# Performance work log

Hardware: AMD Instinct MI355X
Metric: run time of the kernel (lower is better)

## Reference

```python
"""Hybrid chunk-causal streaming-encoder trunk.

DEPTH layers, each one pre-RMSNorm mixer sub-layer with a residual add. The
normalised input goes through ONE combined input projection whose columns are
partitioned among three parallel branches:
  A) forgetting attention (FoX): softmax attention with a data-dependent
     cumulative log-forget-gate bias, per-frame causal, no rotary;
  B) Mamba-2 SSD: grouped B/C, causal depthwise conv on x|B|C, chunked scan,
     D skip, gated grouped RMSNorm with SiLU(z);
  C) differential attention: (softmax1 - lambda * softmax2) V with learned
     lambda, per-head RMSNorm, partial rotary (first quarter of head dims),
     block-causal chunk mask.
A and C carry their own SiLU gate path (Mamba-block widening); B uses its z.
Each branch is projected to D_MODEL, the three are merged by per-channel
sigmoid gates computed from the normalised input, then one output projection.
A final RMSNorm follows the last layer.

Input  x: (BATCH, SEQ, D_MODEL) float32
Output  : (BATCH, SEQ, D_MODEL)
"""
import math
import jax
import jax.numpy as jnp
from jax import lax
import numpy as np

D_MODEL = 1024
BATCH = 16
SEQ = 2048
DEPTH = 2

CHUNK = 64
Q_BLOCK = 128
N_BRANCH = 3
BRANCH_W = D_MODEL
EPS = 1e-6

FOX_HD = 64
FOX_HEADS = BRANCH_W // FOX_HD

SSM_HD = 64
SSM_HEADS = BRANCH_W // SSM_HD
SSM_W = SSM_HEADS * SSM_HD
SSM_GROUPS = 4
SSM_STATE = 128
SSM_CONV_K = 4
SSM_CONV_DIM = SSM_W + 2 * SSM_GROUPS * SSM_STATE

DIFF_HD = 64
DIFF_HEADS = BRANCH_W // (2 * DIFF_HD)
DIFF_QK_W = DIFF_HEADS * 2 * DIFF_HD
DIFF_V_W = DIFF_HEADS * 2 * DIFF_HD
ROPE_THETA = 500000.0
ROT_DIM = DIFF_HD // 4

SPLIT_SIZES = (
    BRANCH_W, BRANCH_W, BRANCH_W, FOX_HEADS, BRANCH_W,
    SSM_W, SSM_CONV_DIM, SSM_HEADS,
    DIFF_QK_W, DIFF_QK_W, DIFF_V_W, DIFF_V_W,
    N_BRANCH * D_MODEL,
)
N_IN = sum(SPLIT_SIZES)


def rmsnorm(x, w):
    x32 = x.astype(jnp.float32)
    y = x32 * lax.rsqrt(jnp.mean(x32 * x32, axis=-1, keepdims=True) + EPS)
    return (y * w.astype(jnp.float32)).astype(x.dtype)


def partial_rope(x, cos, sin):
    half = ROT_DIM // 2
    x1 = x[..., :half]
    x2 = x[..., half:ROT_DIM]
    rest = x[..., ROT_DIM:]
    rot = jnp.concatenate([x1 * cos - x2 * sin, x2 * cos + x1 * sin], axis=-1)
    return jnp.concatenate([rot.astype(x.dtype), rest], axis=-1)


def causal_depthwise_conv(u, w, b):
    y = lax.conv_general_dilated(
        u, w[:, None, :].astype(u.dtype), window_strides=(1,),
        padding=[(SSM_CONV_K - 1, 0)], dimension_numbers=('NWC', 'WIO', 'NWC'),
        feature_group_count=u.shape[-1])
    return y + b


def forgetting_attention(q, k, v, log_f):
    L = q.shape[2]
    F = jnp.cumsum(log_f, axis=-1)
    scale = q.shape[-1] ** -0.5
    outs = []
    for i in range(L // Q_BLOCK):
        q0, q1 = i * Q_BLOCK, (i + 1) * Q_BLOCK
        s = jnp.einsum('bhqd,bhkd->bhqk', q[:, :, q0:q1], k[:, :, :q1]).astype(jnp.float32) * scale
        s = s + F[:, :, q0:q1, None] - F[:, :, None, :q1]
        tq = jnp.arange(q0, q1)[:, None]
        tk = jnp.arange(q1)[None, :]
        s = jnp.where(tk <= tq, s, -jnp.inf)
        p = jax.nn.softmax(s, axis=-1).astype(v.dtype)
        outs.append(jnp.einsum('bhqk,bhkd->bhqd', p, v[:, :, :q1]))
    return jnp.concatenate(outs, axis=2)


def differential_attention(q, k, v, lam):
    L = q.shape[3]
    scale = q.shape[-1] ** -0.5
    outs = []
    for i in range(L // Q_BLOCK):
        q0, q1 = i * Q_BLOCK, (i + 1) * Q_BLOCK
        s = jnp.einsum('bhcqd,bhckd->bhcqk', q[:, :, :, q0:q1], k[:, :, :, :q1]).astype(jnp.float32) * scale
        cq = (jnp.arange(q0, q1) // CHUNK)[:, None]
        ck = (jnp.arange(q1) // CHUNK)[None, :]
        s = jnp.where(ck <= cq, s, -jnp.inf)
        p = jax.nn.softmax(s, axis=-1)
        a = (p[:, :, 0] - lam * p[:, :, 1]).astype(v.dtype)
        outs.append(jnp.einsum('bhqk,bhkd->bhqd', a, v[:, :, :q1]))
    return jnp.concatenate(outs, axis=2)


def ssd_scan(x, dt, a, b, c):
    bsz, L, H, P = x.shape
    G, N = b.shape[-2], b.shape[-1]
    nc = L // CHUNK
    hg = H // G
    x = x.reshape(bsz, nc, CHUNK, G, hg, P)
    dt = dt.reshape(bsz, nc, CHUNK, G, hg)
    b = b.reshape(bsz, nc, CHUNK, G, N)
    c = c.reshape(bsz, nc, CHUNK, G, N)
    xdt = x * dt[..., None].astype(x.dtype)
    a_cs = jnp.cumsum(dt * a.reshape(G, hg), axis=2)
    seg = a_cs[:, :, :, None] - a_cs[:, :, None, :]
    tril = jnp.tril(jnp.ones((CHUNK, CHUNK), dtype=bool))[:, :, None, None]
    decay = jnp.exp(jnp.where(tril, seg, -jnp.inf))
    cb = jnp.einsum('bclgn,bcsgn->bclsg', c, b)
    y_diag = jnp.einsum('bclsg,bclsgh,bcsghp->bclghp', cb, decay, xdt)
    decay_states = jnp.exp(a_cs[:, :, -1:] - a_cs)
    states = jnp.einsum('bcsgn,bcsgh,bcsghp->bcghpn', b, decay_states, xdt)
    chunk_decay = jnp.exp(a_cs[:, :, -1])

    def step(h, inp):
        st, dec = inp
        h_new = h * dec[..., None, None] + st
        return h_new, h

    init = jnp.zeros((bsz, G, hg, P, N), dtype=states.dtype)
    _, prev = lax.scan(step, init, (states.swapaxes(0, 1), chunk_decay.swapaxes(0, 1)))
    prev = prev.swapaxes(0, 1)
    y_off = jnp.einsum('bclgn,bcghpn,bclgh->bclghp', c, prev, jnp.exp(a_cs))
    return (y_diag + y_off).reshape(bsz, L, H, P)


def hybrid_layer(x, layer, norm_w, w_in, b_forget, conv_w, conv_b, dt_bias, a_log,
                 d_skip, ssm_norm_w, diff_lambda, subln_w, w_branch, w_out, cos, sin):
    bsz, L, _ = x.shape
    h = rmsnorm(x, norm_w)
    proj = jnp.einsum('bld,de->ble', h, w_in)
    split_points = np.cumsum(SPLIT_SIZES)[:-1].tolist()
    (fq, fk, fv, ff, fg, sz, sxbc, sdt, dq, dk, dv, dg, mg) = jnp.split(proj, split_points, axis=-1)

    def heads(t, n, d):
        return t.reshape(bsz, L, n, d).transpose(0, 2, 1, 3)
    log_f = jax.nn.log_sigmoid((ff + b_forget).astype(jnp.float32)).transpose(0, 2, 1)
    o_a = forgetting_attention(heads(fq, FOX_HEADS, FOX_HD), heads(fk, FOX_HEADS, FOX_HD),
                               heads(fv, FOX_HEADS, FOX_HD), log_f)
    y_a = o_a.transpose(0, 2, 1, 3).reshape(bsz, L, BRANCH_W) * jax.nn.silu(fg)

    xbc = jax.nn.silu(causal_depthwise_conv(sxbc, conv_w, conv_b))
    gn = SSM_GROUPS * SSM_STATE
    xs, bs, cs = jnp.split(xbc, [SSM_W, SSM_W + gn], axis=-1)
    dt = jax.nn.softplus((sdt + dt_bias).astype(jnp.float32))
    a = -jnp.exp(a_log.astype(jnp.float32))
    xh = xs.reshape(bsz, L, SSM_HEADS, SSM_HD)
    y = ssd_scan(xh, dt, a, bs.reshape(bsz, L, SSM_GROUPS, SSM_STATE),
                 cs.reshape(bsz, L, SSM_GROUPS, SSM_STATE))
    y = (y + xh * d_skip[:, None]).reshape(bsz, L, SSM_W)
    yg = (y * jax.nn.silu(sz)).reshape(bsz, L, SSM_GROUPS, SSM_W // SSM_GROUPS)
    y_b = rmsnorm(yg, jnp.ones((SSM_W // SSM_GROUPS,), jnp.float32)).reshape(bsz, L, SSM_W) * ssm_norm_w

    q = partial_rope(dq.reshape(bsz, L, DIFF_HEADS, 2, DIFF_HD), cos, sin).transpose(0, 2, 3, 1, 4)
    k = partial_rope(dk.reshape(bsz, L, DIFF_HEADS, 2, DIFF_HD), cos, sin).transpose(0, 2, 3, 1, 4)
    v = heads(dv, DIFF_HEADS, 2 * DIFF_HD)
    lam_init = 0.8 - 0.6 * math.exp(-0.3 * layer)
    lp = diff_lambda.astype(jnp.float32)
    lam = jnp.exp(jnp.sum(lp[0] * lp[1])) - jnp.exp(jnp.sum(lp[2] * lp[3])) + lam_init
    o_c = differential_attention(q, k, v, lam)
    o_c = rmsnorm(o_c, subln_w) * (1.0 - lam_init)
    y_c = o_c.transpose(0, 2, 1, 3).reshape(bsz, L, DIFF_V_W) * jax.nn.silu(dg)

    gates = jax.nn.sigmoid(mg).reshape(bsz, L, N_BRANCH, D_MODEL)
    branches = jnp.stack([y_a, y_b, y_c], axis=2)
    proj_br = jnp.einsum('blnw,nwd->blnd', branches, w_branch)
    merged = jnp.sum(gates * proj_br, axis=2)
    return x + jnp.einsum('bld,de->ble', merged, w_out)


def setup_inputs(seed: int = 0) -> dict:
    key = jax.random.key(seed)
    ks = jax.random.split(key, 16)
    f32 = jnp.float32
    x = jax.random.normal(ks[0], (BATCH, SEQ, D_MODEL), f32)
    norm_w = 1.0 + 0.02 * jax.random.normal(ks[1], (DEPTH, D_MODEL), f32)
    w_in = jax.random.normal(ks[2], (DEPTH, D_MODEL, N_IN), f32) * D_MODEL ** -0.5
    b_forget = jax.random.uniform(ks[3], (DEPTH, FOX_HEADS), f32, minval=1.0, maxval=4.0)
    conv_w = jax.random.normal(ks[4], (DEPTH, SSM_CONV_K, SSM_CONV_DIM), f32) * SSM_CONV_K ** -0.5
    conv_b = 0.01 * jax.random.normal(ks[5], (DEPTH, SSM_CONV_DIM), f32)
    dt0 = jnp.exp(jax.random.uniform(ks[6], (DEPTH, SSM_HEADS), f32,
                                     minval=math.log(1e-3), maxval=math.log(1e-1)))
    dt_bias = dt0 + jnp.log(-jnp.expm1(-dt0))
    a_log = jnp.log(jax.random.uniform(ks[7], (DEPTH, SSM_HEADS), f32, minval=1.0, maxval=16.0))
    d_skip = 1.0 + 0.02 * jax.random.normal(ks[8], (DEPTH, SSM_HEADS), f32)
    ssm_norm_w = 1.0 + 0.02 * jax.random.normal(ks[9], (DEPTH, SSM_W), f32)
    diff_lambda = 0.1 * jax.random.normal(ks[10], (DEPTH, 4, DIFF_HD), f32)
    subln_w = 1.0 + 0.02 * jax.random.normal(ks[11], (DEPTH, 2 * DIFF_HD), f32)
    w_branch = jax.random.normal(ks[12], (DEPTH, N_BRANCH, BRANCH_W, D_MODEL), f32) * BRANCH_W ** -0.5
    w_out = jax.random.normal(ks[13], (DEPTH, D_MODEL, D_MODEL), f32) * D_MODEL ** -0.5
    final_norm_w = 1.0 + 0.02 * jax.random.normal(ks[14], (D_MODEL,), f32)
    return {'x': x, 'norm_w': norm_w, 'w_in': w_in, 'b_forget': b_forget, 'conv_w': conv_w,
            'conv_b': conv_b, 'dt_bias': dt_bias, 'a_log': a_log, 'd_skip': d_skip,
            'ssm_norm_w': ssm_norm_w, 'diff_lambda': diff_lambda, 'subln_w': subln_w,
            'w_branch': w_branch, 'w_out': w_out, 'final_norm_w': final_norm_w}


def reference(x, norm_w, w_in, b_forget, conv_w, conv_b, dt_bias, a_log, d_skip,
              ssm_norm_w, diff_lambda, subln_w, w_branch, w_out, final_norm_w):
    L = x.shape[1]
    pos = jnp.arange(L, dtype=jnp.float32)
    inv_freq = ROPE_THETA ** (-jnp.arange(0, ROT_DIM, 2, dtype=jnp.float32) / ROT_DIM)
    ang = pos[:, None] * inv_freq[None, :]
    cos = jnp.cos(ang)[:, None, None, :]
    sin = jnp.sin(ang)[:, None, None, :]
    for layer in range(DEPTH):
        x = hybrid_layer(x, layer, norm_w[layer], w_in[layer], b_forget[layer], conv_w[layer],
                         conv_b[layer], dt_bias[layer], a_log[layer], d_skip[layer],
                         ssm_norm_w[layer], diff_lambda[layer], subln_w[layer],
                         w_branch[layer], w_out[layer], cos, sin)
    return rmsnorm(x, final_norm_w)
```

## Files before the change

kernel.hip:

```cpp
#include <hip/hip_runtime.h>
#include <hip/hip_cooperative_groups.h>
#include <cstdio>
#include <cstdint>
#include <cstddef>
#include <cmath>
namespace cg = cooperative_groups;
namespace pg8 {
#define PG8_LAS __attribute__((address_space(3)))
typedef unsigned short bf16_t;
typedef short bf16x8 __attribute__((ext_vector_type(8)));
typedef float f32x4 __attribute__((ext_vector_type(4)));
typedef unsigned u32x4 __attribute__((ext_vector_type(4)));
constexpr int BM = 256, BK = 64, HALF = 128, HTB = HALF * BK * 2  , STAGE_BYTES = 8 * HTB, NXCD = 8, WGM = 8;

__host__ __device__ __forceinline__ int lds_byte(int r, int c) { const int st = (r >> 4) * 2 + (c >> 5), rr = r & 15, cc = c & 31, ob = rr * 64 + cc * 2; return st * 1024 + (ob ^ (((ob >> 9) & 1) << 5)); }
__host__ __device__ __forceinline__ void stage_rc(int b, int& R, int& C) { const int st = b / 1024, sb = b % 1024, swz = sb ^ (((sb >> 9) & 1) << 5); R = (st >> 1) * 16 + swz / 64; C = (st & 1) * 32 + (swz % 64) / 2; }
__host__ __device__ __forceinline__ int perm32(int rho) { const int n = rho >> 4, i = rho & 15; return 8 * (i >> 2) + 4 * n + (i & 3); }

struct Unit { int pm, pn; };
struct Gemm { const bf16_t* A; const bf16_t* Bt; int M, N, K, lda; };

struct StaticOrder {
    int nM, nN, nwg, G, c;
    __host__ __device__ void init(int M, int N, int G_, int c_) { nM = M / BM; nN = N / BM; nwg = nM * nN; G = G_; c = c_; }
// ... 429 lines not shown
    const int h = 4 * g + hh;
    float* ST = (float*)(ws + WS_ST) + ((size_t)(bl * 32 + c) * 16 + h) * 8192;
#pragma unroll
    for (int i = 0; i < 4; ++i)
#pragma unroll
        for (int j = 0; j < 4; ++j) *(f32x4*)(ST + (16 * j + fr) * 128 + 64 * nh + 16 * i + 4 * fq) = acc[i][j];
    if (tid < 4) ((float*)(ws + WS_CD))[(bl * 32 + c) * 16 + 4 * g + tid] = __expf(ACS[tid * 64 + 63]);
}

__device__ __forceinline__ void ssd_scan_unit(const Args& a, int u) {
    THREAD_IDS();
    const int qt = u & 3, h = (u >> 2) & 15, bl = u >> 6;
    float* ST = (float*)(a.ws + WS_ST); const float* CD = (const float*)(a.ws + WS_CD);
    const int e = qt * 2048 + tid * 4;
    f32x4 sv[32];
#pragma unroll
    for (int c = 0; c < 32; ++c) sv[c] = *(const f32x4*)(ST + ((size_t)(bl * 32 + c) * 16 + h) * 8192 + e);
    f32x4 hc = (f32x4){0.f, 0.f, 0.f, 0.f};
#pragma unroll
    for (int c = 0; c < 32; ++c) { const float dec = CD[(bl * 32 + c) * 16 + h];
        *(f32x4*)(ST + ((size_t)(bl * 32 + c) * 16 + h) * 8192 + e) = hc; hc = hc * dec + sv[c]; }
}

__device__ __forceinline__ void ssd_out_unit(const Args& a, int layer, int u, unsigned char* lds, bool dry = false) {
    THREAD_IDS();
    const int g = u & 3, c = (u >> 2) & 31, bl = u >> 7;
    unsigned char* ws = a.ws;
    bf16_t* PROJ = (bf16_t*)(ws + WS_PROJ);
    const size_t row0 = (size_t)bl * SEQ + c * 64;
    ssd_acs(lds, (const float*)(ws + WS_SMALL), row0, g, a.in[7] + layer * 16, wave, lane);
    const int cgi = tid & 63, pg = tid >> 6;
    {
        const int chx = (cgi < 32) ? (g * 256 + cgi * 8) : (cgi < 48) ? (1024 + g * 128 + (cgi - 32) * 8) : (1536 + g * 128 + (cgi - 48) * 8);
        float v[8][8];
        conv8x8(v, PROJ + row0 * LDP + C_XBC + chx, pg, c, a.in[4] + (size_t)layer * 4 * 2048 + chx, a.in[5] + layer * 2048 + chx);
        if (cgi < 32) put_T(lds + SL_XT, cgi * 8, pg * 8, v);
        else if (cgi < 48) put_N(lds + SL_B, (cgi - 32) * 8, pg * 8, v);
        else put_N(lds + SL_C, (cgi - 48) * 8, pg * 8, v);
    }
    __syncthreads();
    const float* ACS = (const float*)(lds + SL_ACS); const float* DTL = (const float*)(lds + SL_DT);
    const int fr = lane & 15, fq = lane >> 4, hh = wave >> 1, lh = wave & 1, h = 4 * g + hh;
    const float* PV = (const float*)(ws + WS_ST) + ((size_t)(bl * 32 + c) * 16 + h) * 8192;
    f32x4 acc[4][2], dd[4][2];
#pragma unroll
    for (int i = 0; i < 4; ++i)
#pragma unroll
        for (int j = 0; j < 2; ++j) { acc[i][j] = (f32x4){0.f, 0.f, 0.f, 0.f}; dd[i][j] = (f32x4){0.f, 0.f, 0.f, 0.f}; }
#pragma unroll
    for (int ks = 0; ks < 4; ++ks) {
        bf16x8 cf[2];
#pragma unroll
        for (int lt = 0; lt < 2; ++lt) cf[lt] = *(const bf16x8*)(lds + SL_C + (32 * lh + 16 * lt + fr) * BNP + (32 * ks + 8 * fq) * 2);
#pragma unroll
        for (int pt = 0; pt < 4; ++pt) { const float* pp = PV + (16 * pt + fr) * 128 + 32 * ks + 8 * fq;
            const f32x4 x0 = *(const f32x4*)pp, x1 = *(const f32x4*)(pp + 4);
            u32x4 w; w.x = pk2(x0.x, x0.y); w.y = pk2(x0.z, x0.w); w.z = pk2(x1.x, x1.y); w.w = pk2(x1.z, x1.w);
            const bf16x8 af = __builtin_bit_cast(bf16x8, w);
#pragma unroll
            for (int lt = 0; lt < 2; ++lt) acc[pt][lt] = MFMA16(af, cf[lt], acc[pt][lt]); }
#pragma unroll
        for (int st = 0; st < 4; ++st) if (st < 2 || lh) { const bf16x8 bfv = *(const bf16x8*)(lds + SL_B + (16 * st + fr) * BNP + (32 * ks + 8 * fq) * 2);
#pragma unroll
            for (int lt = 0; lt < 2; ++lt) dd[st][lt] = MFMA16(bfv, cf[lt], dd[st][lt]); }
    }
    float acl[2];
#pragma unroll
    for (int lt = 0; lt < 2; ++lt) { acl[lt] = ACS[hh * 64 + 32 * lh + 16 * lt + fr]; const float e = __expf(acl[lt]);
#pragma unroll
        for (int pt = 0; pt < 4; ++pt) acc[pt][lt] *= e; }
#pragma unroll
    for (int st = 0; st < 4; ++st) if (st < 2 || lh) {
#pragma unroll
        for (int r = 0; r < 4; ++r) { const int s = 16 * st + 4 * fq + r; const float as = ACS[hh * 64 + s], ds = DTL[hh * 64 + s];
#pragma unroll
            for (int lt = 0; lt < 2; ++lt) { const int l = 32 * lh + 16 * lt + fr; dd[st][lt][r] = (s <= l) ? dd[st][lt][r] * __expf(acl[lt] - as) * ds : 0.f; } }
    }
#pragma unroll
    for (int kk = 0; kk < 2; ++kk) if (kk == 0 || lh) {
        bf16x8 mb[2];
#pragma unroll
        for (int lt = 0; lt < 2; ++lt) { u32x4 w; w.x = pk2(dd[2 * kk][lt][0], dd[2 * kk][lt][1]); w.y = pk2(dd[2 * kk][lt][2], dd[2 * kk][lt][3]);
            w.z = pk2(dd[2 * kk + 1][lt][0], dd[2 * kk + 1][lt][1]); w.w = pk2(dd[2 * kk + 1][lt][2], dd[2 * kk + 1][lt][3]); mb[lt] = __builtin_bit_cast(bf16x8, w); }
#pragma unroll
        for (int pt = 0; pt < 4; ++pt) { const unsigned char* xr = lds + SL_XT + (hh * 64 + 16 * pt + fr) * XTP + (32 * kk + 4 * fq) * 2;
            const u32x2 lo = *(const u32x2*)xr, hi2 = *(const u32x2*)(xr + 32);
            const bf16x8 af = __builtin_bit_cast(bf16x8, (u32x4){lo.x, lo.y, hi2.x, hi2.y});
#pragma unroll
            for (int lt = 0; lt < 2; ++lt) acc[pt][lt] = MFMA16(af, mb[lt], acc[pt][lt]); }
    }
    const float dsk = a.in[8][layer * 16 + h];
    float ss[2] = {0.f, 0.f};
#pragma unroll
    for (int lt = 0; lt < 2; ++lt) { const int l = 32 * lh + 16 * lt + fr;
#pragma unroll
        for (int pt = 0; pt < 4; ++pt) { const int p4 = 16 * pt + 4 * fq;
            const u32x2 zw = *(const u32x2*)(PROJ + (row0 + l) * LDP + C_SZ + h * 64 + p4);
            const float zz[4] = {bflo(zw.x), bfhi(zw.x), bflo(zw.y), bfhi(zw.y)};
#pragma unroll
            for (int r = 0; r < 4; ++r) { const float xv = bf1(*(const bf16_t*)(lds + SL_XT + (hh * 64 + p4 + r) * XTP + l * 2));
                const float y = (acc[pt][lt][r] + xv * dsk) * zz[r]; acc[pt][lt][r] = y; ss[lt] += y * y; } } }
#pragma unroll
    for (int lt = 0; lt < 2; ++lt) { ss[lt] += __shfl_xor(ss[lt], 16); ss[lt] += __shfl_xor(ss[lt], 32);
        if (fq == 0) ((float*)(lds + SL_PART))[hh * 64 + 32 * lh + 16 * lt + fr] = ss[lt]; }
    __syncthreads();
    const float* nw = a.in[9] + layer * 1024 + h * 64;
#pragma unroll
    for (int lt = 0; lt < 2; ++lt) { const int l = 32 * lh + 16 * lt + fr; const float* pr = (const float*)(lds + SL_PART);
        const float tot = (pr[l] + pr[64 + l]) + (pr[128 + l] + pr[192 + l]);
        const float rs = rsqrtf(tot * (1.0f / 256.0f) + EPS);
#pragma unroll
        for (int pt = 0; pt < 4; ++pt) { const int p4 = 16 * pt + 4 * fq; const f32x4 wv = *(const f32x4*)(nw + p4);
            u32x2 o; o.x = pk2(acc[pt][lt][0] * rs * wv.x, acc[pt][lt][1] * rs * wv.y); o.y = pk2(acc[pt][lt][2] * rs * wv.z, acc[pt][lt][3] * rs * wv.w);
            if (dry) *(u32x2*)((bf16_t*)(ws + WS_M16) + (row0 + l) * 1024 + h * 64 + p4) = o; else *(u32x2*)(PROJ + (row0 + l) * LDP + C_SZ + h * 64 + p4) = o; } }
}

__device__ __forceinline__ void fcum_unit(const Args& a, int fu) {
    THREAD_IDS();
    const int task = fu * 8 + wave, bl = task >> 4, h = task & 15;
    const float* sm = (const float*)(a.ws + WS_SMALL) + ((size_t)bl * SEQ + lane * 32) * 32 + h;
    float v[32]; float run = 0.f;
#pragma unroll
    for (int i = 0; i < 32; ++i) { run += sm[i * 32]; v[i] = run; }
    float sc = run;
#pragma unroll
    for (int o = 1; o < 64; o <<= 1) { const float t = __shfl_up(sc, o); if (lane >= o) sc += t; }
    const float off = sc - run;
    float* F = (float*)(a.ws + WS_F2) + (size_t)task * SEQ + lane * 32;
#pragma unroll
    for (int i = 0; i < 32; i += 4) *(f32x4*)(F + i) = (f32x4){(off + v[i]) * LOG2E, (off + v[i + 1]) * LOG2E, (off + v[i + 2]) * LOG2E, (off + v[i + 3]) * LOG2E};
}
__device__ __forceinline__ void rope_unit(const Args& a, int ru) {
    THREAD_IDS();
    const int row = ru * 64 + (tid >> 3), j = tid & 7, pos = row & (SEQ - 1);
    bf16_t* PROJ = (bf16_t*)(a.ws + WS_PROJ);
    const f32x2* cs = (const f32x2*)(a.ws + WS_ROPE) + pos * 8;
    f32x2 t[8];
#pragma unroll
    for (int i = 0; i < 8; ++i) t[i] = cs[i];
#pragma unroll
    for (int k = 0; k < 4; ++k) { const int hc = 4 * j + k; const int col = (hc < 16) ? (C_DQ + hc * 64) : (C_DK + (hc - 16) * 64);
        u32x4* p = (u32x4*)(PROJ + (size_t)row * LDP + col);
        const u32x4 a1 = p[0], a2 = p[1]; u32x4 o1, o2;
#pragma unroll
        for (int w = 0; w < 4; ++w) {
            const float x1l = bflo(a1[w]), x1h = bfhi(a1[w]), x2l = bflo(a2[w]), x2h = bfhi(a2[w]);
            const f32x2 c0 = t[2 * w], c1 = t[2 * w + 1];
            o1[w] = pk2(x1l * c0.x - x2l * c0.y, x1h * c1.x - x2h * c1.y);
            o2[w] = pk2(x2l * c0.x + x1l * c0.y, x2h * c1.x + x1h * c1.y); }
        p[0] = o1; p[1] = o2; }
}

__device__ __forceinline__ v4i16_t vtr(const unsigned char* p) { return __builtin_amdgcn_ds_read_tr16_b64_v4i16((LAS v4i16_t*)(LAS unsigned char*)p); }
template <int DV, bool FOX>
__device__ __forceinline__ void attn_pass(f32x16 (&o)[DV / 32], float& l_out, const bf16_t* Qw, const bf16_t* Kb, const bf16_t* Vb, const float* F2,
                                          int q0, unsigned char* lds) {
    THREAD_IDS(); const int wid = wave;
    constexpr int KP = 144, VP = DV * 2 + 64, OFF_K = 0, OFF_V = 64 * KP, OFF_F = OFF_V + 64 * VP, NV = DV / 64;
    const int r32 = lane & 31, hi = lane >> 5;
    const int NT = (q0 + 256) / 64, my_nt = (q0 + 32 * wid) / 64 + 1;
    bf16x8 qf[4];
#pragma unroll
    for (int d0 = 0; d0 < 4; ++d0) qf[d0] = *(const bf16x8*)(Qw + (size_t)r32 * LDP + d0 * 16 + hi * 8);
    const float fq = FOX ? F2[q0 + 32 * wid + r32] : 0.f;
    float m = -INFINITY, l = 0.f;
#pragma unroll
    for (int i = 0; i < DV / 32; ++i)
#pragma unroll
        for (int r = 0; r < 16; ++r) o[i][r] = 0.f;
    u32x4 kreg, vreg[NV]; float freg = 0.f;
    const int krow = tid >> 3, kch = tid & 7;
#define ATT_LOAD(t) do { kreg = *(const u32x4*)(Kb + (size_t)(64 * (t) + krow) * LDP + kch * 8); \
        _Pragma("unroll") for (int i_ = 0; i_ < NV; ++i_) { const int idx_ = tid + 512 * i_; const int vr_ = (DV == 64) ? (idx_ >> 3) : (idx_ >> 4), vc_ = (DV == 64) ? (idx_ & 7) : (idx_ & 15); \
            vreg[i_] = *(const u32x4*)(Vb + (size_t)(64 * (t) + vr_) * LDP + vc_ * 8); } \
        if (FOX && tid < 64) freg = F2[64 * (t) + tid]; } while (0)
#define ATT_STORE() do { *(u32x4*)(lds + OFF_K + krow * KP + kch * 16) = kreg; \
        _Pragma("unroll") for (int i_ = 0; i_ < NV; ++i_) { const int idx_ = tid + 512 * i_; const int vr_ = (DV == 64) ? (idx_ >> 3) : (idx_ >> 4), vc_ = (DV == 64) ? (idx_ & 7) : (idx_ & 15); \
            *(u32x4*)(lds + OFF_V + vr_ * VP + vc_ * 16) = vreg[i_]; } \
        if (FOX && tid < 64) ((float*)(lds + OFF_F))[tid] = freg; } while (0)
    __syncthreads();
    ATT_LOAD(0); ATT_STORE();
    __syncthreads();
    for (int t = 0; t < NT; ++t) {
        if (t + 1 < NT) ATT_LOAD(t + 1);
        if (t < my_nt) {
            f32x16 p0, p1;
#pragma unroll
            for (int r = 0; r < 16; ++r) { p0[r] = 0.f; p1[r] = 0.f; }
#pragma unroll
            for (int d0 = 0; d0 < 4; ++d0) {
                const bf16x8 k0 = *(const bf16x8*)(lds + OFF_K + r32 * KP + d0 * 32 + hi * 16);
                const bf16x8 k1 = *(const bf16x8*)(lds + OFF_K + (32 + r32) * KP + d0 * 32 + hi * 16);
                p0 = MFMA32(k0, qf[d0], p0); p1 = MFMA32(k1, qf[d0], p1);
            }
            if (FOX) {
                const float* fk = (const float*)(lds + OFF_F);
#pragma unroll
                for (int g4 = 0; g4 < 4; ++g4) { const f32x4 fa = *(const f32x4*)(fk + 8 * g4 + 4 * hi), fb = *(const f32x4*)(fk + 32 + 8 * g4 + 4 * hi);
#pragma unroll
                    for (int i = 0; i < 4; ++i) { p0[4 * g4 + i] = p0[4 * g4 + i] * C2 + (fq - fa[i]); p1[4 * g4 + i] = p1[4 * g4 + i] * C2 + (fq - fb[i]); } }
                if (t == my_nt - 1) { const int qpos = q0 + 32 * wid + r32;
#pragma unroll
                    for (int r = 0; r < 16; ++r) { const int kp = 64 * t + crow(r, hi); if (kp > qpos) p0[r] = -INFINITY; if (kp + 32 > qpos) p1[r] = -INFINITY; } }
            } else {
#pragma unroll
                for (int r = 0; r < 16; ++r) { p0[r] *= C2; p1[r] *= C2; }
            }
            float mx = fmaxf(p0[0], p1[0]);
#pragma unroll
            for (int r = 1; r < 16; ++r) mx = fmaxf(mx, fmaxf(p0[r], p1[r]));
            mx = fmaxf(mx, __shfl_xor(mx, 32));
            const float mn = fmaxf(m, mx), alpha = __builtin_amdgcn_exp2f(m - mn);
            m = mn;
            float rsum = 0.f;
#pragma unroll
            for (int r = 0; r < 16; ++r) { p0[r] = __builtin_amdgcn_exp2f(p0[r] - mn); p1[r] = __builtin_amdgcn_exp2f(p1[r] - mn); rsum += p0[r] + p1[r]; }
            l = l * alpha + rsum;
#pragma unroll
            for (int i = 0; i < DV / 32; ++i)
#pragma unroll
                for (int r = 0; r < 16; ++r) o[i][r] *= alpha;
            bf16x8 pf[4];
            { u32x4 w;
              w.x = pk2(p0[0], p0[1]); w.y = pk2(p0[2], p0[3]); w.z = pk2(p0[4], p0[5]); w.w = pk2(p0[6], p0[7]); pf[0] = __builtin_bit_cast(bf16x8, w);
              w.x = pk2(p0[8], p0[9]); w.y = pk2(p0[10], p0[11]); w.z = pk2(p0[12], p0[13]); w.w = pk2(p0[14], p0[15]); pf[1] = __builtin_bit_cast(bf16x8, w);
              w.x = pk2(p1[0], p1[1]); w.y = pk2(p1[2], p1[3]); w.z = pk2(p1[4], p1[5]); w.w = pk2(p1[6], p1[7]); pf[2] = __builtin_bit_cast(bf16x8, w);
              w.x = pk2(p1[8], p1[9]); w.y = pk2(p1[10], p1[11]); w.z = pk2(p1[12], p1[13]); w.w = pk2(p1[14], p1[15]); pf[3] = __builtin_bit_cast(bf16x8, w); }
            const unsigned char* vb = lds + OFF_V + (4 * hi + ((lane & 15) >> 2)) * VP + (16 * ((lane >> 4) & 1) + 4 * (lane & 3)) * 2;
#pragma unroll
            for (int ks = 0; ks < 4; ++ks)
#pragma unroll
                for (int dvt = 0; dvt < DV / 32; ++dvt) {
                    const v4i16_t lo = vtr(vb + 16 * ks * VP + dvt * 64), h8 = vtr(vb + (16 * ks + 8) * VP + dvt * 64);
                    const bf16x8 vf = (bf16x8){lo[0], lo[1], lo[2], lo[3], h8[0], h8[1], h8[2], h8[3]};
                    o[dvt] = MFMA32(vf, pf[ks], o[dvt]);
                    if (DV == 128) __builtin_amdgcn_sched_barrier(0);
                }
        }
        __syncthreads();
        if (t + 1 < NT) ATT_STORE();
        __syncthreads();
    }
#undef ATT_LOAD
#undef ATT_STORE
    l_out = l + __shfl_xor(l, 32);
}

__device__ __forceinline__ void fox_unit(const Args& a, int bh, int qb, unsigned char* lds, bool dry = false) {
    THREAD_IDS(); const int wid = wave;
    const int bl = bh >> 4, h = bh & 15, q0 = qb * 256, r32 = lane & 31, hi = lane >> 5;
    bf16_t* PROJ = (bf16_t*)(a.ws + WS_PROJ);
    const size_t rowb = (size_t)bl * SEQ;
    f32x16 o[2]; float l;
    attn_pass<64, true>(o, l, PROJ + (rowb + q0 + 32 * wid) * LDP + C_FQ + h * 64, PROJ + rowb * LDP + C_FK + h * 64, PROJ + rowb * LDP + C_FV + h * 64,
                        (const float*)(a.ws + WS_F2) + (size_t)bh * SEQ, q0, lds);
    const float inv = 1.0f / l;
    bf16_t* orow = PROJ + (rowb + q0 + 32 * wid + r32) * LDP;
    bf16_t* owr = dry ? (bf16_t*)(a.ws + WS_M16) + (rowb + q0 + 32 * wid + r32) * 1024 : orow + C_FQ;
#pragma unroll
    for (int dvt = 0; dvt < 2; ++dvt)
#pragma unroll
        for (int g4 = 0; g4 < 4; ++g4) { const int dv = 32 * dvt + 8 * g4 + 4 * hi;
            const u32x2 gw = *(const u32x2*)(orow + C_FG + h * 64 + dv);
            u32x2 w; w.x = pk2(o[dvt][4 * g4] * inv * bflo(gw.x), o[dvt][4 * g4 + 1] * inv * bfhi(gw.x)); w.y = pk2(o[dvt][4 * g4 + 2] * inv * bflo(gw.y), o[dvt][4 * g4 + 3] * inv * bfhi(gw.y));
            *(u32x2*)(owr + h * 64 + dv) = w; }
}
__device__ __forceinline__ void diff_unit(const Args& a, int layer, int bh, int qb, unsigned char* lds, bool dry = false) {
    THREAD_IDS(); const int wid = wave;
    const int bl = bh >> 3, h = bh & 7, q0 = qb * 256, r32 = lane & 31, hi = lane >> 5;
    bf16_t* PROJ = (bf16_t*)(a.ws + WS_PROJ);
    const size_t rowb = (size_t)bl * SEQ;
    const float lam = ((const float*)(a.ws + WS_LAM))[layer * 2], lami = ((const float*)(a.ws + WS_LAM))[layer * 2 + 1];
    f32x16 o1[4]; float l1, l2;
    float* scr = (float*)(a.ws + WS_M32) + ((size_t)((bh * 8 + qb) * 8 + wid) * 64 + lane) * 64;
    attn_pass<128, false>(o1, l1, PROJ + (rowb + q0 + 32 * wid) * LDP + C_DQ + h * 128, PROJ + rowb * LDP + C_DK + h * 128, PROJ + rowb * LDP + C_DV + h * 128, nullptr, q0, lds);
    { const float inv = 1.0f / l1;
#pragma unroll
      for (int i = 0; i < 4; ++i)
#pragma unroll
          for (int r = 0; r < 16; r += 4) *(f32x4*)(scr + i * 16 + r) = (f32x4){o1[i][r] * inv, o1[i][r + 1] * inv, o1[i][r + 2] * inv, o1[i][r + 3] * inv}; }
    attn_pass<128, false>(o1, l2, PROJ + (rowb + q0 + 32 * wid) * LDP + C_DQ + h * 128 + 64, PROJ + rowb * LDP + C_DK + h * 128 + 64, PROJ + rowb * LDP + C_DV + h * 128, nullptr, q0, lds);
    const float sc2 = lam / l2; float ss = 0.f;
#pragma unroll
    for (int i = 0; i < 4; ++i)
#pragma unroll
        for (int r = 0; r < 16; r += 4) { const f32x4 c1 = *(const f32x4*)(scr + i * 16 + r);
#pragma unroll
            for (int k = 0; k < 4; ++k) { const float v = c1[k] - sc2 * o1[i][r + k]; o1[i][r + k] = v; ss += v * v; } }
    ss += __shfl_xor(ss, 32);
    const float rs = rsqrtf(ss * (1.0f / 128.0f) + EPS) * (1.0f - lami);
    bf16_t* orow = PROJ + (rowb + q0 + 32 * wid + r32) * LDP;
    const float* sw = a.in[11] + layer * 128;
    bf16_t* owr = dry ? (bf16_t*)(a.ws + WS_M16) + (rowb + q0 + 32 * wid + r32) * 1024 : orow + C_DQ;
#pragma unroll
    for (int dvt = 0; dvt < 4; ++dvt)
#pragma unroll
        for (int g4 = 0; g4 < 4; ++g4) { const int dv = 32 * dvt + 8 * g4 + 4 * hi;
            const u32x2 gw = *(const u32x2*)(orow + C_DG + h * 128 + dv); const f32x4 wv = *(const f32x4*)(sw + dv);
            u32x2 w; w.x = pk2(o1[dvt][4 * g4] * rs * wv.x * bflo(gw.x), o1[dvt][4 * g4 + 1] * rs * wv.y * bfhi(gw.x));
            w.y = pk2(o1[dvt][4 * g4 + 2] * rs * wv.z * bflo(gw.y), o1[dvt][4 * g4 + 3] * rs * wv.w * bfhi(gw.y));
            *(u32x2*)(owr + h * 128 + dv) = w; }
}

#define XB_TMO      128
#define XB_XCNT(j)  (256  + 64 * (j))
#define XB_XSUB(j)  (1280 + 64 * (j))
#define XB_XGEN(j)  (2304 + 64 * (j))
#define XB_TOP      3328
#define XB_TOPGEN   3392
#define XCD_BAR_WORDS 3456
#define XB_SPIN_CAP (1u << 18)

__device__ __forceinline__ unsigned xb_ld(unsigned* p)              { return __hip_atomic_load(p, __ATOMIC_RELAXED, __HIP_MEMORY_SCOPE_AGENT); }
__device__ __forceinline__ unsigned xb_add(unsigned* p, unsigned v) { return __hip_atomic_fetch_add(p, v, __ATOMIC_RELAXED, __HIP_MEMORY_SCOPE_AGENT); }
__device__ __forceinline__ unsigned xb_xcc_id() { return (unsigned)__builtin_amdgcn_s_getreg((3 << 11) | 20) & 0xFu; }
#define XB_SPIN(cond, bar) do { unsigned _sp = 0; while (cond) { __builtin_amdgcn_s_sleep(1); \
    if ((++_sp & 255u) == 0u) { if (xb_ld(&(bar)[XB_TMO])) break; if (_sp > XB_SPIN_CAP) { atomicAdd(&(bar)[XB_TMO], 1u); break; } } } } while (0)

struct XcdBarrier {
    unsigned* bar; unsigned x;
    volatile LAS unsigned* st;
};

__device__ __forceinline__ XcdBarrier xcd_barrier_post(unsigned* bar, volatile LAS unsigned* st) {
    XcdBarrier b; b.bar = bar; b.x = xb_xcc_id(); b.st = st;
    if (threadIdx.x == 0) (void)xb_add(&bar[XB_XCNT(b.x)], 1u);
    return b;
}
__device__ __forceinline__ void xcd_barrier_complete(unsigned* bar, unsigned x, unsigned& nloc, unsigned& nx) {
    const unsigned G = gridDim.x * gridDim.y * gridDim.z;
    unsigned sum, cnt, mine, sp = 0u;
    for (;;) {
        sum = 0u; cnt = 0u; mine = 0u;
#pragma unroll
        for (unsigned j = 0; j < 16; ++j) { const unsigned c = xb_ld(&bar[XB_XCNT(j)]); sum += c; cnt += (c > 0u) ? 1u : 0u; mine = (j == x) ? c : mine; }
        if (sum == G) break;
        __builtin_amdgcn_s_sleep(1);
        if ((++sp & 255u) == 0u) { if (xb_ld(&bar[XB_TMO])) break; if (sp > XB_SPIN_CAP) { atomicAdd(&bar[XB_TMO], 1u); break; } }
    }
    nloc = mine > 0u ? mine : 1u; nx = cnt > 0u ? cnt : 1u;
}

__device__ __forceinline__ void xcd_barrier(const XcdBarrier& b) {
    asm volatile("s_waitcnt vmcnt(0)" ::: "memory");
    __syncthreads();
    if (threadIdx.x == 0) {
        unsigned* bar = b.bar;
        __builtin_amdgcn_s_waitcnt(0);
        unsigned nloc = b.st[0], nx = b.st[1];
        if (nloc == 0u) { xcd_barrier_complete(bar, b.x, nloc, nx); b.st[0] = nloc; b.st[1] = nx; }
        const unsigned old = xb_add(&bar[XB_XSUB(b.x)], 1u);
        const unsigned gen = old / nloc;
        if (old + 1u == (gen + 1u) * nloc) {
            __builtin_amdgcn_fence(__ATOMIC_RELEASE, "agent");
            asm volatile("s_waitcnt vmcnt(0)" ::: "memory");
            const unsigned og = xb_add(&bar[XB_TOP], 1u);
            const unsigned tg = og / nx;
            if (og + 1u == (tg + 1u) * nx) xb_add(&bar[XB_TOPGEN], 1u);
            else XB_SPIN(xb_ld(&bar[XB_TOPGEN]) == tg, bar);
            __builtin_amdgcn_fence(__ATOMIC_ACQUIRE, "agent");
            xb_add(&bar[XB_XGEN(b.x)], 1u);
            asm volatile("s_waitcnt vmcnt(0)" ::: "memory");
        } else {
            XB_SPIN(xb_ld(&bar[XB_XGEN(b.x)]) == gen, bar);
            __builtin_amdgcn_fence(__ATOMIC_ACQUIRE, "agent");
            asm volatile("s_waitcnt vmcnt(0)" ::: "memory");
        }
    }
    __syncthreads();
}

__global__ void __launch_bounds__(NTHR, 2) hybrid_fwd(Args args) {
    extern __shared__ __attribute__((aligned(16))) unsigned char lds[];
    cg::grid_group grid = cg::this_grid();
    unsigned char* ws = args.ws;
    unsigned* CTR = (unsigned*)(ws + WS_CTR);
    LAS unsigned char* ldsl = (LAS unsigned char*)lds;

#ifndef PHM
#define PHM 0xffff
#endif
    { volatile LAS unsigned* st0 = (volatile LAS unsigned*)(ldsl + LDS_MISC + 64); if (threadIdx.x < 2) st0[threadIdx.x] = 0u; }
    if (blockIdx.x == 0) { unsigned* bw = (unsigned*)(ws + WS_BAR); for (int i = threadIdx.x; i < XCD_BAR_WORDS; i += NTHR) bw[i] = 0u; }
    __syncthreads();
    p0_prologue(args, lds);
    grid.sync();
    const XcdBarrier xbar = xcd_barrier_post((unsigned*)(ws + WS_BAR), (volatile LAS unsigned*)(ldsl + LDS_MISC + 64));
#define GRID_SYNC() xcd_barrier(xbar)
    for (int layer = 0; layer < 2; ++layer) {
        const float* xin = (layer == 0) ? args.in[0] : args.out;
        if (PHM & 2) norm_rows<true>(xin, args.in[1] + layer * 1024, (bf16_t*)(ws + WS_H), nullptr);
        GRID_SYNC();
        for (int g = 0; g < NGRP; ++g) {
// ... 83 lines not shown
```

Measured before the change: 6.460 ms.

## Double-buffer attention K/V tiles in LDS and trim online-softmax overhead

The attention inner loop now alternates between two LDS stages. The next K/V/forget tile is stored into the other buffer and the following tile is prefetched, so each iteration needs one barrier instead of two. The softmax is also trimmed: the per-query forget term is dropped because softmax is invariant to a per-row shift, the row max uses v_max3, the rescale of the accumulators is skipped when no lane's max increased, and a scheduling barrier is removed. The cost is twice the LDS per workgroup, which may reduce occupancy and relies on the caller having allocated enough shared memory.

```diff
diff --git a/kernel.hip b/kernel.hip
--- a/kernel.hip
+++ b/kernel.hip
@@ -605,17 +605,17 @@
 }
 
 __device__ __forceinline__ v4i16_t vtr(const unsigned char* p) { return __builtin_amdgcn_ds_read_tr16_b64_v4i16((LAS v4i16_t*)(LAS unsigned char*)p); }
+__device__ __forceinline__ float max3f(float a, float b, float c) { float r; asm("v_max3_f32 %0, %1, %2, %3" : "=v"(r) : "v"(a), "v"(b), "v"(c)); return r; }
 template <int DV, bool FOX>
 __device__ __forceinline__ void attn_pass(f32x16 (&o)[DV / 32], float& l_out, const bf16_t* Qw, const bf16_t* Kb, const bf16_t* Vb, const float* F2,
                                           int q0, unsigned char* lds) {
     THREAD_IDS(); const int wid = wave;
-    constexpr int KP = 144, VP = DV * 2 + 64, OFF_K = 0, OFF_V = 64 * KP, OFF_F = OFF_V + 64 * VP, NV = DV / 64;
+    constexpr int KP = 144, VP = DV * 2 + 64, OFF_K = 0, OFF_V = 64 * KP, OFF_F = OFF_V + 64 * VP, STAGE = OFF_F + 256, NV = DV / 64;
     const int r32 = lane & 31, hi = lane >> 5;
     const int NT = (q0 + 256) / 64, my_nt = (q0 + 32 * wid) / 64 + 1;
     bf16x8 qf[4];
 #pragma unroll
     for (int d0 = 0; d0 < 4; ++d0) qf[d0] = *(const bf16x8*)(Qw + (size_t)r32 * LDP + d0 * 16 + hi * 8);
-    const float fq = FOX ? F2[q0 + 32 * wid + r32] : 0.f;
     float m = -INFINITY, l = 0.f;
 #pragma unroll
     for (int i = 0; i < DV / 32; ++i)
@@ -627,31 +627,32 @@
         _Pragma("unroll") for (int i_ = 0; i_ < NV; ++i_) { const int idx_ = tid + 512 * i_; const int vr_ = (DV == 64) ? (idx_ >> 3) : (idx_ >> 4), vc_ = (DV == 64) ? (idx_ & 7) : (idx_ & 15); \
             vreg[i_] = *(const u32x4*)(Vb + (size_t)(64 * (t) + vr_) * LDP + vc_ * 8); } \
         if (FOX && tid < 64) freg = F2[64 * (t) + tid]; } while (0)
-#define ATT_STORE() do { *(u32x4*)(lds + OFF_K + krow * KP + kch * 16) = kreg; \
+#define ATT_STORE(sb_) do { *(u32x4*)((sb_) + OFF_K + krow * KP + kch * 16) = kreg; \
         _Pragma("unroll") for (int i_ = 0; i_ < NV; ++i_) { const int idx_ = tid + 512 * i_; const int vr_ = (DV == 64) ? (idx_ >> 3) : (idx_ >> 4), vc_ = (DV == 64) ? (idx_ & 7) : (idx_ & 15); \
-            *(u32x4*)(lds + OFF_V + vr_ * VP + vc_ * 16) = vreg[i_]; } \
-        if (FOX && tid < 64) ((float*)(lds + OFF_F))[tid] = freg; } while (0)
-    __syncthreads();
-    ATT_LOAD(0); ATT_STORE();
+            *(u32x4*)((sb_) + OFF_V + vr_ * VP + vc_ * 16) = vreg[i_]; } \
+        if (FOX && tid < 64) ((float*)((sb_) + OFF_F))[tid] = freg; } while (0)
+    __syncthreads();
+    ATT_LOAD(0); ATT_STORE(lds);
+    if (NT > 1) ATT_LOAD(1);
     __syncthreads();
     for (int t = 0; t < NT; ++t) {
-        if (t + 1 < NT) ATT_LOAD(t + 1);
+        const unsigned char* sb = lds + (t & 1) * STAGE;
         if (t < my_nt) {
             f32x16 p0, p1;
 #pragma unroll
             for (int r = 0; r < 16; ++r) { p0[r] = 0.f; p1[r] = 0.f; }
 #pragma unroll
             for (int d0 = 0; d0 < 4; ++d0) {
-                const bf16x8 k0 = *(const bf16x8*)(lds + OFF_K + r32 * KP + d0 * 32 + hi * 16);
-                const bf16x8 k1 = *(const bf16x8*)(lds + OFF_K + (32 + r32) * KP + d0 * 32 + hi * 16);
+                const bf16x8 k0 = *(const bf16x8*)(sb + OFF_K + r32 * KP + d0 * 32 + hi * 16);
+                const bf16x8 k1 = *(const bf16x8*)(sb + OFF_K + (32 + r32) * KP + d0 * 32 + hi * 16);
                 p0 = MFMA32(k0, qf[d0], p0); p1 = MFMA32(k1, qf[d0], p1);
             }
             if (FOX) {
-                const float* fk = (const float*)(lds + OFF_F);
+                const float* fk = (const float*)(sb + OFF_F);
 #pragma unroll
                 for (int g4 = 0; g4 < 4; ++g4) { const f32x4 fa = *(const f32x4*)(fk + 8 * g4 + 4 * hi), fb = *(const f32x4*)(fk + 32 + 8 * g4 + 4 * hi);
 #pragma unroll
-                    for (int i = 0; i < 4; ++i) { p0[4 * g4 + i] = p0[4 * g4 + i] * C2 + (fq - fa[i]); p1[4 * g4 + i] = p1[4 * g4 + i] * C2 + (fq - fb[i]); } }
+                    for (int i = 0; i < 4; ++i) { p0[4 * g4 + i] = p0[4 * g4 + i] * C2 - fa[i]; p1[4 * g4 + i] = p1[4 * g4 + i] * C2 - fb[i]; } }
                 if (t == my_nt - 1) { const int qpos = q0 + 32 * wid + r32;
 #pragma unroll
                     for (int r = 0; r < 16; ++r) { const int kp = 64 * t + crow(r, hi); if (kp > qpos) p0[r] = -INFINITY; if (kp + 32 > qpos) p1[r] = -INFINITY; } }
@@ -659,27 +660,31 @@
 #pragma unroll
                 for (int r = 0; r < 16; ++r) { p0[r] *= C2; p1[r] *= C2; }
             }
-            float mx = fmaxf(p0[0], p1[0]);
-#pragma unroll
-            for (int r = 1; r < 16; ++r) mx = fmaxf(mx, fmaxf(p0[r], p1[r]));
-            mx = fmaxf(mx, __shfl_xor(mx, 32));
-            const float mn = fmaxf(m, mx), alpha = __builtin_amdgcn_exp2f(m - mn);
-            m = mn;
-            float rsum = 0.f;
-#pragma unroll
-            for (int r = 0; r < 16; ++r) { p0[r] = __builtin_amdgcn_exp2f(p0[r] - mn); p1[r] = __builtin_amdgcn_exp2f(p1[r] - mn); rsum += p0[r] + p1[r]; }
-            l = l * alpha + rsum;
-#pragma unroll
-            for (int i = 0; i < DV / 32; ++i)
-#pragma unroll
-                for (int r = 0; r < 16; ++r) o[i][r] *= alpha;
+            float ma = max3f(p0[0], p0[1], p1[0]), mb = max3f(p0[2], p0[3], p1[1]);
+            ma = max3f(ma, p1[2], p1[3]);
+#pragma unroll
+            for (int r = 4; r < 16; r += 4) { ma = max3f(ma, p0[r], p0[r + 1]); mb = max3f(mb, p0[r + 2], p0[r + 3]); ma = max3f(ma, p1[r], p1[r + 1]); mb = max3f(mb, p1[r + 2], p1[r + 3]); }
+            float mx = max3f(ma, mb, ma);
+            mx = max3f(mx, __shfl_xor(mx, 32), mx);
+            if (__any(mx > m)) {
+                const float mn = max3f(m, mx, mx), alpha = __builtin_amdgcn_exp2f(m - mn);
+                m = mn; l *= alpha;
+#pragma unroll
+                for (int i = 0; i < DV / 32; ++i)
+#pragma unroll
+                    for (int r = 0; r < 16; ++r) o[i][r] *= alpha;
+            }
+            float rsa = 0.f, rsb = 0.f;
+#pragma unroll
+            for (int r = 0; r < 16; ++r) { p0[r] = __builtin_amdgcn_exp2f(p0[r] - m); p1[r] = __builtin_amdgcn_exp2f(p1[r] - m); rsa += p0[r]; rsb += p1[r]; }
+            l += rsa + rsb;
             bf16x8 pf[4];
             { u32x4 w;
               w.x = pk2(p0[0], p0[1]); w.y = pk2(p0[2], p0[3]); w.z = pk2(p0[4], p0[5]); w.w = pk2(p0[6], p0[7]); pf[0] = __builtin_bit_cast(bf16x8, w);
               w.x = pk2(p0[8], p0[9]); w.y = pk2(p0[10], p0[11]); w.z = pk2(p0[12], p0[13]); w.w = pk2(p0[14], p0[15]); pf[1] = __builtin_bit_cast(bf16x8, w);
               w.x = pk2(p1[0], p1[1]); w.y = pk2(p1[2], p1[3]); w.z = pk2(p1[4], p1[5]); w.w = pk2(p1[6], p1[7]); pf[2] = __builtin_bit_cast(bf16x8, w);
               w.x = pk2(p1[8], p1[9]); w.y = pk2(p1[10], p1[11]); w.z = pk2(p1[12], p1[13]); w.w = pk2(p1[14], p1[15]); pf[3] = __builtin_bit_cast(bf16x8, w); }
-            const unsigned char* vb = lds + OFF_V + (4 * hi + ((lane & 15) >> 2)) * VP + (16 * ((lane >> 4) & 1) + 4 * (lane & 3)) * 2;
+            const unsigned char* vb = sb + OFF_V + (4 * hi + ((lane & 15) >> 2)) * VP + (16 * ((lane >> 4) & 1) + 4 * (lane & 3)) * 2;
 #pragma unroll
             for (int ks = 0; ks < 4; ++ks)
 #pragma unroll
@@ -687,11 +692,9 @@
                     const v4i16_t lo = vtr(vb + 16 * ks * VP + dvt * 64), h8 = vtr(vb + (16 * ks + 8) * VP + dvt * 64);
                     const bf16x8 vf = (bf16x8){lo[0], lo[1], lo[2], lo[3], h8[0], h8[1], h8[2], h8[3]};
                     o[dvt] = MFMA32(vf, pf[ks], o[dvt]);
-                    if (DV == 128) __builtin_amdgcn_sched_barrier(0);
                 }
         }
-        __syncthreads();
-        if (t + 1 < NT) ATT_STORE();
+        if (t + 1 < NT) { ATT_STORE(lds + ((t + 1) & 1) * STAGE); if (t + 2 < NT) ATT_LOAD(t + 2); }
         __syncthreads();
     }
 #undef ATT_LOAD
```

Measured after the change: 6.355 ms. About the same (-1.6%).
